# Kernel optimization log

Measured on AMD Instinct MI355X. Metric: run time of the kernel, lower is better.

## Reference

```python
import math
import jax, jax.numpy as jnp
from jax import lax

D_MODEL = 1024
BATCH = 4
SEQ = 8192
DEPTH = 2

PLE_DIM = 256
N_EVEN = (DEPTH + 1) // 2
N_ODD = DEPTH // 2

DA_HEADS = 4
DA_HEAD_DIM = 64
DA_V_DIM = 2 * DA_HEAD_DIM
DA_QK_WIDTH = DA_HEADS * 2 * DA_HEAD_DIM
DA_WIDTH = DA_HEADS * DA_V_DIM

HG_HEADS = 4
HG_KDIM = 128
HG_VDIM = 128
HG_KWIDTH = HG_HEADS * HG_KDIM
HG_WIDTH = HG_HEADS * HG_VDIM
HG_CHUNK = 64

DL_HEADS = 16
DL_HEAD_DIM = D_MODEL // DL_HEADS
DL_PAIRS = ((128, 1), (512, 4), (2048, 16))

FFN_DIM = 4 * D_MODEL
ROPE_THETA = 500000.0
ROT_DIM = 64 // 4
ALPHA = (2 * DEPTH) ** 0.25
BETA = (8 * DEPTH) ** -0.25
LN_EPS = 1e-5
Q_BLOCK = 128


def layer_norm(x, g, b):
    xf = x.astype(jnp.float32)
    mu = jnp.mean(xf, -1, keepdims=True)
    var = jnp.mean(jnp.square(xf - mu), -1, keepdims=True)
    return ((xf - mu) * lax.rsqrt(var + LN_EPS) * g + b).astype(x.dtype)


def rms_norm(x, g):
    xf = x.astype(jnp.float32)
    return (xf * lax.rsqrt(jnp.mean(xf * xf, -1, keepdims=True) + LN_EPS) * g).astype(x.dtype)


def rope_tables(seq):
    inv = ROPE_THETA ** (-jnp.arange(0, ROT_DIM, 2, dtype=jnp.float32) / ROT_DIM)
    ang = jnp.arange(seq, dtype=jnp.float32)[:, None] * inv[None, :]
    return jnp.cos(ang), jnp.sin(ang)


def partial_rope(x, cos, sin):
    half = ROT_DIM // 2
    x1, x2, xp = x[..., :half], x[..., half:ROT_DIM], x[..., ROT_DIM:]
    c, s = cos.astype(x.dtype), sin.astype(x.dtype)
    return jnp.concatenate([x1 * c - x2 * s, x1 * s + x2 * c, xp], axis=-1)


def diff_attention(qa, ka, va, lam_params, sub_g, lam_init, cos, sin):
    B, S = qa.shape[:2]
    q = partial_rope(qa.transpose(0, 2, 3, 1, 4), cos, sin) * (DA_HEAD_DIM ** -0.5)
    k = partial_rope(ka.transpose(0, 2, 3, 1, 4), cos, sin)
    v = va.transpose(0, 2, 1, 3)
    lp = lam_params.astype(jnp.float32)
    lam = jnp.exp(jnp.sum(lp[0] * lp[1])) - jnp.exp(jnp.sum(lp[2] * lp[3])) + lam_init
    nb = S // Q_BLOCK
    qb = q.reshape(B, DA_HEADS, 2, nb, Q_BLOCK, DA_HEAD_DIM).transpose(3, 0, 1, 2, 4, 5)
    kpos = jnp.arange(S)

    def block(args):
        qi, i = args
        s = jnp.einsum('bhcqd,bhckd->bhcqk', qi, k).astype(jnp.float32)
        qpos = i * Q_BLOCK + jnp.arange(Q_BLOCK)
        s = jnp.where(kpos[None, :] <= qpos[:, None], s, -jnp.inf)
        pr = jax.nn.softmax(s, axis=-1)
        a = pr[:, :, 0] - lam * pr[:, :, 1]
        return jnp.einsum('bhqk,bhkd->bhqd', a.astype(v.dtype), v)

    o = lax.map(block, (qb, jnp.arange(nb)))
    o = o.transpose(1, 2, 0, 3, 4).reshape(B, DA_HEADS, S, DA_V_DIM)
    o = rms_norm(o, sub_g) * (1.0 - lam_init)
    return o.transpose(0, 2, 1, 3).reshape(B, S, DA_WIDTH)


def hgrn2(hq, hf, hi, hg, lb, out_g):
    B, S, H, dk = hq.shape
    dv = hi.shape[-1]
    f32 = jnp.float32
    q = jax.nn.silu(hq.astype(f32))
    f = lb + (1.0 - lb) * jax.nn.sigmoid(hf.astype(f32))
    kk = 1.0 - f
    logf = jnp.log(f)
    C = HG_CHUNK
    n = S // C

    def chunks(t):
        return t.reshape(B, n, C, H, t.shape[-1]).transpose(1, 0, 3, 2, 4)

    qc, kc, lc, vc = chunks(q), chunks(kk), chunks(logf), chunks(hi.astype(f32))
    b = jnp.cumsum(lc, axis=-2)
    b_last = b[..., C - 1:C, :]
    b_mid = b[..., C // 2 - 1:C // 2, :]
    a = jnp.einsum('nbhtk,nbhsk->nbhts', qc * jnp.exp(b - b_mid), kc * jnp.exp(b_mid - b))
    a = jnp.where(jnp.tril(jnp.ones((C, C), bool)), a, 0.0)
    o_intra = jnp.einsum('nbhts,nbhsv->nbhtv', a, vc)
    q_out = qc * jnp.exp(b)
    k_st = kc * jnp.exp(b_last - b)
    decay = jnp.exp(b_last[..., 0, :])

    def step(state, xs):
        qo, ks, vv, dc = xs
        o_inter = jnp.einsum('bhtk,bhkv->bhtv', qo, state)
        state = dc[..., None] * state + jnp.einsum('bhsk,bhsv->bhkv', ks, vv)
        return state, o_inter

    s0 = jnp.zeros((B, H, dk, dv), f32)
    _, o_inter = lax.scan(step, s0, (q_out, k_st, vc, decay))
    o = (o_intra + o_inter).transpose(1, 0, 3, 2, 4).reshape(B, S, H, dv)
    o = rms_norm(o, out_g) * jax.nn.silu(hg.astype(f32))
    return o.reshape(B, S, H * dv).astype(hi.dtype)


def even_mixer(x, w_in, w_out, lam_params, sub_g, lb, hg_g, lam_init, cos, sin):
    B, S, _ = x.shape
    h = x @ w_in
    sizes = (DA_QK_WIDTH, DA_QK_WIDTH, DA_WIDTH, HG_KWIDTH, HG_KWIDTH, HG_WIDTH, HG_WIDTH)
    cuts = [sum(sizes[:i + 1]) for i in range(len(sizes) - 1)]
    qa, ka, va, hq, hf, hi, hg = jnp.split(h, cuts, axis=-1)
    o_a = diff_attention(qa.reshape(B, S, DA_HEADS, 2, DA_HEAD_DIM),
                         ka.reshape(B, S, DA_HEADS, 2, DA_HEAD_DIM),
                         va.reshape(B, S, DA_HEADS, DA_V_DIM),
                         lam_params, sub_g, lam_init, cos, sin)
    o_b = hgrn2(hq.reshape(B, S, HG_HEADS, HG_KDIM), hf.reshape(B, S, HG_HEADS, HG_KDIM),
                hi.reshape(B, S, HG_HEADS, HG_VDIM), hg.reshape(B, S, HG_HEADS, HG_VDIM),
                lb.reshape(HG_HEADS, HG_KDIM), hg_g)
    return jnp.concatenate([o_a.astype(x.dtype), o_b.astype(x.dtype)], axis=-1) @ w_out


def dilated_branch(q, k, v, dil, span):
    B, H, S, hd = q.shape
    L = S // dil

    def to_res(t):
        return t.reshape(B, H, L, dil, hd).transpose(0, 1, 3, 2, 4)

    blk = span
    nb = -(-L // blk)
    pad = nb * blk - L

    def padl(t, front):
        return jnp.pad(t, ((0, 0), (0, 0), (0, 0), (front, pad), (0, 0)))

    qp = padl(to_res(q), 0).reshape(B, H, dil, nb, blk, hd)
    kp = padl(to_res(k), blk).reshape(B, H, dil, nb + 1, blk, hd)
    vp = padl(to_res(v), blk).reshape(B, H, dil, nb + 1, blk, hd)
    kw = jnp.concatenate([kp[:, :, :, :-1], kp[:, :, :, 1:]], axis=-2)
    vw = jnp.concatenate([vp[:, :, :, :-1], vp[:, :, :, 1:]], axis=-2)
    s = jnp.einsum('bhrnqd,bhrnkd->bhrnqk', qp, kw).astype(jnp.float32)
    a_idx = jnp.arange(blk)[:, None]
    c_idx = jnp.arange(2 * blk)[None, :]
    dist = blk + a_idx - c_idx
    key_idx = (jnp.arange(nb)[:, None, None] - 1) * blk + c_idx[None]
    valid = (dist >= 0)[None] & (dist <= span)[None] & (key_idx >= 0)
    s = jnp.where(valid, s, -jnp.inf)
    m = jnp.max(s, axis=-1, keepdims=True)
    e = jnp.exp(s - m)
    den = jnp.sum(e, axis=-1)
    o = jnp.einsum('bhrnqk,bhrnkd->bhrnqd', e.astype(v.dtype), vw) / den[..., None].astype(v.dtype)
    lse = m[..., 0] + jnp.log(den)
    o = o.reshape(B, H, dil, nb * blk, hd)[:, :, :, :L].transpose(0, 1, 3, 2, 4).reshape(B, H, S, hd)
    lse = lse.reshape(B, H, dil, nb * blk)[..., :L].transpose(0, 1, 3, 2).reshape(B, H, S)
    return o, lse


def odd_mixer(x, w_in, w_out, cos, sin):
    B, S, D = x.shape
    q, k, v = jnp.split(x @ w_in, 3, axis=-1)

    def heads(t):
        return t.reshape(B, S, DL_HEADS, DL_HEAD_DIM).transpose(0, 2, 1, 3)

    q = partial_rope(heads(q), cos, sin) * (DL_HEAD_DIM ** -0.5)
    k = partial_rope(heads(k), cos, sin)
    v = heads(v)
    outs, lses = [], []
    for (w, d) in DL_PAIRS:
        o, lse = dilated_branch(q, k, v, d, w // d)
        outs.append(o)
        lses.append(lse)
    wts = jax.nn.softmax(jnp.stack(lses, axis=0), axis=0)
    o = jnp.einsum('gbhs,gbhsd->bhsd', wts.astype(v.dtype), jnp.stack(outs, axis=0))
    return o.transpose(0, 2, 1, 3).reshape(B, S, D) @ w_out


def setup_inputs(seed: int = 0) -> dict:
    key = jax.random.key(seed)
    ks = jax.random.split(key, 20)
    f32 = jnp.float32

    def nrm(k, shape, s):
        return jax.random.normal(k, shape, f32) * s

    def gain(k, shape):
        return 1.0 + 0.02 * jax.random.normal(k, shape, f32)

    even_in = 2 * DA_QK_WIDTH + DA_WIDTH + 2 * HG_KWIDTH + 2 * HG_WIDTH
    return {
        "x": nrm(ks[0], (BATCH, SEQ, D_MODEL), 1.0),
        "p": nrm(ks[1], (DEPTH, BATCH, SEQ, PLE_DIM), 1.0),
        "ev_w_in": nrm(ks[2], (N_EVEN, D_MODEL, even_in), D_MODEL ** -0.5),
        "ev_w_out": nrm(ks[3], (N_EVEN, DA_WIDTH + HG_WIDTH, D_MODEL), BETA * (DA_WIDTH + HG_WIDTH) ** -0.5),
        "da_lambda": nrm(ks[4], (N_EVEN, 4, DA_HEAD_DIM), 0.1),
        "da_subln_g": gain(ks[5], (N_EVEN, DA_V_DIM)),
        "hg_lb_logits": nrm(ks[6], (N_EVEN + 1, HG_KWIDTH), 0.1),
        "hg_norm_g": gain(ks[7], (N_EVEN, HG_VDIM)),
        "od_w_in": nrm(ks[8], (N_ODD, D_MODEL, 3 * D_MODEL), D_MODEL ** -0.5),
        "od_w_out": nrm(ks[9], (N_ODD, D_MODEL, D_MODEL), BETA * D_MODEL ** -0.5),
        "ln1_g": gain(ks[10], (DEPTH, D_MODEL)),
        "ln1_b": nrm(ks[11], (DEPTH, D_MODEL), 0.02),
        "ffn_w1": nrm(ks[12], (DEPTH, D_MODEL, FFN_DIM), D_MODEL ** -0.5),
        "ffn_w2": nrm(ks[13], (DEPTH, FFN_DIM, D_MODEL), BETA * FFN_DIM ** -0.5),
        "ln2_g": gain(ks[14], (DEPTH, D_MODEL)),
        "ln2_b": nrm(ks[15], (DEPTH, D_MODEL), 0.02),
        "ple_w_proj": nrm(ks[16], (DEPTH, PLE_DIM, D_MODEL), PLE_DIM ** -0.5),
        "ple_w_gate": nrm(ks[17], (DEPTH, D_MODEL, D_MODEL), D_MODEL ** -0.5),
        "ple_norm_g": gain(ks[18], (DEPTH, D_MODEL)),
    }


def reference(x, p, ev_w_in, ev_w_out, da_lambda, da_subln_g, hg_lb_logits, hg_norm_g,
              od_w_in, od_w_out, ln1_g, ln1_b, ffn_w1, ffn_w2, ln2_g, ln2_b,
              ple_w_proj, ple_w_gate, ple_norm_g):
    S = x.shape[1]
    cos, sin = rope_tables(S)
    lb_all = jnp.cumsum(jax.nn.softmax(hg_lb_logits.astype(jnp.float32), axis=0), axis=0)
    for l in range(DEPTH):
        j = l // 2
        if l % 2 == 0:
            lam_init = 0.8 - 0.6 * math.exp(-0.3 * l)
            mix = even_mixer(x, ev_w_in[j], ev_w_out[j], da_lambda[j], da_subln_g[j],
                             lb_all[j], hg_norm_g[j], lam_init, cos, sin)
        else:
            mix = odd_mixer(x, od_w_in[j], od_w_out[j], cos, sin)
        x = layer_norm(ALPHA * x + mix, ln1_g[l], ln1_b[l])
        hdn = jnp.square(jax.nn.relu(x @ ffn_w1[l]))
        x = layer_norm(ALPHA * x + hdn @ ffn_w2[l], ln2_g[l], ln2_b[l])
        e = rms_norm(p[l] @ ple_w_proj[l], ple_norm_g[l])
        x = x + jax.nn.sigmoid(x @ ple_w_gate[l]) * e
    return x
```

## Files before the change

kernel.hip:

```cpp
#include <hip/hip_runtime.h>
#include <hip/hip_cooperative_groups.h>
#include <cstdio>
#include <cstdint>
namespace cg = cooperative_groups;
namespace pg8 {
#define PG8_LAS __attribute__((address_space(3)))
typedef unsigned short bf16_t;
typedef short bf16x8 __attribute__((ext_vector_type(8)));
typedef float f32x4 __attribute__((ext_vector_type(4)));
typedef unsigned u32x4 __attribute__((ext_vector_type(4)));
constexpr int BM = 256, BK = 64, HALF = 128, HTB = HALF * BK * 2  , STAGE_BYTES = 8 * HTB, NXCD = 8, WGM = 8;

__host__ __device__ __forceinline__ int lds_byte(int r, int c) { const int st = (r >> 4) * 2 + (c >> 5), rr = r & 15, cc = c & 31, ob = rr * 64 + cc * 2; return st * 1024 + (ob ^ (((ob >> 9) & 1) << 5)); }
__host__ __device__ __forceinline__ void stage_rc(int b, int& R, int& C) { const int st = b / 1024, sb = b % 1024, swz = sb ^ (((sb >> 9) & 1) << 5); R = (st >> 1) * 16 + swz / 64; C = (st & 1) * 32 + (swz % 64) / 2; }
__host__ __device__ __forceinline__ int perm32(int rho) { const int n = rho >> 4, i = rho & 15; return 8 * (i >> 2) + 4 * n + (i & 3); }

struct Unit { int pm, pn; };
struct Gemm { const bf16_t* A; const bf16_t* Bt; int M, N, K; };

struct StaticOrder {
    int nM, nN, nwg, G, c;
    __host__ __device__ void init(int M, int N, int G_, int c_) { nM = M / BM; nN = N / BM; nwg = nM * nN; G = G_; c = c_; }
    __host__ __device__ bool next(int i, Unit& u) const {
        const long L = (long)i * G + c; if (L >= nwg) return false;
// ... 141 lines not shown
            const float sgn = fq == 0 ? -1.f : 1.f; const int lane = fq * 16 + fr;
            const int fqc = fq & 1;
#pragma unroll
            for (int ai = 0; ai < 2; ++ai)
#pragma unroll
                for (int m = 0; m < 4; ++m) {
                    const int pos = (row0 + ai * HALF + m * 16) & 8191;
                    const float* cp = cs + pos * 8;
#pragma unroll
                    for (int n = 0; n < 2; ++n) {
                        const f32x4 cv = *(const f32x4*)(cp + 4 * n), sv = *(const f32x4*)(cp + 65536 + 4 * n);
#pragma unroll
                        for (int bj = 0; bj < 2; ++bj)
#pragma unroll
                            for (int e = 0; e < 4; ++e) {
                                const float v = acc[ai][bj][m][n][e]; const float pv = shx(v, 16, lane);
                                const float nv = v * cv[e] + sgn * pv * sv[e];
                                acc[ai][bj][m][n][e] = (fq < 2) ? nv : v;
                            }
                        asm volatile("" ::: "memory");
                    }
                }
            (void)fqc;
        }
        if (st) {
            float muv[2][4], rsv[2][4];
#pragma unroll
            for (int ai = 0; ai < 2; ++ai)
#pragma unroll
                for (int m = 0; m < 4; ++m) { const int row = row0 + ai * HALF + m * 16; const f32x2 sv = *(const f32x2*)(st + 2 * row); muv[ai][m] = sv.x; rsv[ai][m] = sv.y; }
#pragma unroll
            for (int ai = 0; ai < 2; ++ai)
#pragma unroll
                for (int m = 0; m < 4; ++m) { const float mu = muv[ai][m] * (1.f / 1024.f); rsv[ai][m] = 1.0f / sqrtf(rsv[ai][m] * (1.f / 1024.f) - mu * mu + 1e-5f); muv[ai][m] = mu; }
#pragma unroll
            for (int bj = 0; bj < 2; ++bj) {
                const f32x4 c1a = *(const f32x4*)(c1 + col0 + bj * HALF), c1b = *(const f32x4*)(c1 + col0 + bj * HALF + 4), c2a = *(const f32x4*)(c2 + col0 + bj * HALF), c2b = *(const f32x4*)(c2 + col0 + bj * HALF + 4);
#pragma unroll
                for (int ai = 0; ai < 2; ++ai)
#pragma unroll
                    for (int m = 0; m < 4; ++m) { const float mu = muv[ai][m], rstd = rsv[ai][m];
                        acc[ai][bj][m][0] = (acc[ai][bj][m][0] - mu * c1a) * rstd + c2a; acc[ai][bj][m][1] = (acc[ai][bj][m][1] - mu * c1b) * rstd + c2b; }
            }
        }
        const float sc = (colt < scale_cols) ? QSCALE : 1.f;
#pragma unroll
        for (int ai = 0; ai < 2; ++ai)
#pragma unroll
            for (int m = 0; m < 4; ++m) { bf16_t* rowp = O + (size_t)(row0 + ai * HALF + m * 16) * ldc + col0;
#pragma unroll
                for (int bj = 0; bj < 2; ++bj) { f32x4 v0 = acc[ai][bj][m][0], v1 = acc[ai][bj][m][1];
                    if (act == 1) {
#pragma unroll
                        for (int e = 0; e < 4; ++e) { float a = fmaxf(v0[e], 0.f), b = fmaxf(v1[e], 0.f); v0[e] = a * a; v1[e] = b * b; } }
                    v0 = v0 * sc; v1 = v1 * sc; u32x4 w; w.x = cvt_pk_bf16(v0[0], v0[1]); w.y = cvt_pk_bf16(v0[2], v0[3]); w.z = cvt_pk_bf16(v1[0], v1[1]); w.w = cvt_pk_bf16(v1[2], v1[3]);
                    *(u32x4*)(rowp + bj * HALF) = w; } }
    }
};
struct EpiResid {
    static constexpr bool PERM = false, AFTER_DRAIN = false;
    const bf16_t* xinb; bf16_t* outb; const float* st_in; const float* g; const float* b; float* st_out;
    __device__ __forceinline__ void operator()(f32x4 (&acc)[2][2][4][2], const Unit& u, int wr, int wc, int fr, int fq) const {
        typedef unsigned u32x2v __attribute__((ext_vector_type(2)));
        { int ln_; asm volatile("v_mbcnt_lo_u32_b32 %0, -1, 0\n\tv_mbcnt_hi_u32_b32 %0, -1, %0" : "=v"(ln_)); fr = ln_ & 15; fq = ln_ >> 4; }
        const int lane = fq * 16 + fr;
        const int col0 = u.pn * BM + wc * 32 + 4 * fq;
        f32x4 gv[2][2], bv[2][2];
        if (st_in) {
#pragma unroll
            for (int bj = 0; bj < 2; ++bj)
#pragma unroll
                for (int n = 0; n < 2; ++n) { gv[bj][n] = *(const f32x4*)(g + col0 + bj * HALF + n * 16); bv[bj][n] = *(const f32x4*)(b + col0 + bj * HALF + n * 16); } }
#pragma unroll
        for (int ai = 0; ai < 2; ++ai) {
            const int rowa = u.pm * BM + ai * HALF + wr * 64 + fr;
            float mu[4], rstd[4];
            u32x2v xw[4][2][2];
#pragma unroll
            for (int m = 0; m < 4; ++m)
#pragma unroll
                for (int bj = 0; bj < 2; ++bj)
#pragma unroll
                    for (int n = 0; n < 2; ++n) xw[m][bj][n] = *(const u32x2v*)(xinb + (size_t)(rowa + m * 16) * 1024 + col0 + bj * HALF + n * 16);
#pragma unroll
            for (int m = 0; m < 4; ++m) { mu[m] = 0.f; rstd[m] = 1.f;
                if (st_in) { const f32x2 sv = *(const f32x2*)(st_in + 2 * (rowa + m * 16)); mu[m] = sv.x * (1.f / 1024.f); rstd[m] = 1.0f / sqrtf(sv.y * (1.f / 1024.f) - mu[m] * mu[m] + 1e-5f); } }
#pragma unroll
            for (int m = 0; m < 4; ++m) { const int row = rowa + m * 16; const size_t off = (size_t)row * 1024 + col0;
                float s1 = 0.f, s2 = 0.f;
#pragma unroll
                for (int bj = 0; bj < 2; ++bj)
#pragma unroll
                    for (int n = 0; n < 2; ++n) { const size_t o2 = off + bj * HALF + n * 16;
                        const u32x2v w0 = xw[m][bj][n]; f32x4 x1 = {__uint_as_float(w0.x << 16), __uint_as_float(w0.x & 0xffff0000u), __uint_as_float(w0.y << 16), __uint_as_float(w0.y & 0xffff0000u)};
                        if (st_in) x1 = (x1 - mu[m]) * rstd[m] * gv[bj][n] + bv[bj][n];
                        const f32x4 y = x1 * 1.4142135623730951f + acc[ai][bj][m][n];
                        u32x2v w; w.x = cvt_pk_bf16(y[0], y[1]); w.y = cvt_pk_bf16(y[2], y[3]); *(u32x2v*)(outb + o2) = w;
                        s1 += (y[0] + y[1]) + (y[2] + y[3]); s2 += (y[0] * y[0] + y[1] * y[1]) + (y[2] * y[2] + y[3] * y[3]); }
                s1 += shx(s1, 16, lane); s1 += shx(s1, 32, lane); s2 += shx(s2, 16, lane); s2 += shx(s2, 32, lane);
                if (fq == 0) { atomicAdd(st_out + 2 * row, s1); atomicAdd(st_out + 2 * row + 1, s2); } }
            asm volatile("" ::: "memory");
        }
    }
};
struct EpiE {
    static constexpr bool PERM = true, AFTER_DRAIN = false;
    bf16_t* O; float* rowss;
    __device__ __forceinline__ void operator()(f32x4 (&acc)[2][2][4][2], const Unit& u, int wr, int wc, int fr, int fq) const {
        { int ln_; asm volatile("v_mbcnt_lo_u32_b32 %0, -1, 0\n\tv_mbcnt_hi_u32_b32 %0, -1, %0" : "=v"(ln_)); fr = ln_ & 15; fq = ln_ >> 4; }
        const int row0 = u.pm * BM + wr * 64 + fr; const int col0 = u.pn * BM + wc * 32 + 8 * fq; const int lane = fq * 16 + fr;
#pragma unroll
        for (int ai = 0; ai < 2; ++ai)
#pragma unroll
            for (int m = 0; m < 4; ++m) { const int row = row0 + ai * HALF + m * 16; bf16_t* rowp = O + (size_t)row * 1024 + col0; float ss = 0.f;
#pragma unroll
                for (int bj = 0; bj < 2; ++bj) { const f32x4 v0 = acc[ai][bj][m][0], v1 = acc[ai][bj][m][1];
                    ss += (v0[0] * v0[0] + v0[1] * v0[1]) + (v0[2] * v0[2] + v0[3] * v0[3]) + (v1[0] * v1[0] + v1[1] * v1[1]) + (v1[2] * v1[2] + v1[3] * v1[3]);
                    u32x4 w; w.x = cvt_pk_bf16(v0[0], v0[1]); w.y = cvt_pk_bf16(v0[2], v0[3]); w.z = cvt_pk_bf16(v1[0], v1[1]); w.w = cvt_pk_bf16(v1[2], v1[3]);
                    *(u32x4*)(rowp + bj * HALF) = w; }
                ss += shx(ss, 16, lane); ss += shx(ss, 32, lane);
                if (fq == 0) atomicAdd(rowss + row, ss); }
    }
};
struct EpiGate {
    static constexpr bool PERM = false, AFTER_DRAIN = false;
    float* x; const bf16_t* yb; const float* st; const float* g2; const float* b2; const float* c1; const float* c2; const bf16_t* E; const float* rowss; const float* gp; bf16_t* xb;
    __device__ __forceinline__ void operator()(f32x4 (&acc)[2][2][4][2], const Unit& u, int wr, int wc, int fr, int fq) const {
        typedef unsigned u32x2v __attribute__((ext_vector_type(2)));
        { int ln_; asm volatile("v_mbcnt_lo_u32_b32 %0, -1, 0\n\tv_mbcnt_hi_u32_b32 %0, -1, %0" : "=v"(ln_)); fr = ln_ & 15; fq = ln_ >> 4; }
        const int col0 = u.pn * BM + wc * 32 + 4 * fq;
#pragma unroll
        for (int ai = 0; ai < 2; ++ai)
#pragma unroll
        for (int mp = 0; mp < 2; ++mp) {
            const int rowa = u.pm * BM + ai * HALF + wr * 64 + mp * 32 + fr;
            const bf16_t* ybp = yb + (size_t)rowa * 1024 + col0; const bf16_t* ep = E + (size_t)rowa * 1024 + col0;
            u32x2v yw[2][2][2], ew[2][2][2]; float mu[2], rstd[2], rs[2];
#pragma unroll
            for (int m = 0; m < 2; ++m)
#pragma unroll
                for (int bj = 0; bj < 2; ++bj)
#pragma unroll
                    for (int n = 0; n < 2; ++n) { const int o2 = m * 16 * 1024 + bj * HALF + n * 16; yw[m][bj][n] = *(const u32x2v*)(ybp + o2); ew[m][bj][n] = *(const u32x2v*)(ep + o2); }
#pragma unroll
            for (int m = 0; m < 2; ++m) { const int row = rowa + m * 16; const f32x2 sv = *(const f32x2*)(st + 2 * row); rs[m] = rowss[row]; mu[m] = sv.x; rstd[m] = sv.y; }
#pragma unroll
            for (int m = 0; m < 2; ++m) { rs[m] = 1.0f / sqrtf(rs[m] * (1.0f / 1024.0f) + 1e-5f); mu[m] *= (1.f / 1024.f); rstd[m] = 1.0f / sqrtf(rstd[m] * (1.f / 1024.f) - mu[m] * mu[m] + 1e-5f); }
#pragma unroll
            for (int bj = 0; bj < 2; ++bj)
#pragma unroll
                for (int n = 0; n < 2; ++n) { const int c = col0 + bj * HALF + n * 16;
                    const f32x4 gv = *(const f32x4*)(gp + c), g2v = *(const f32x4*)(g2 + c), b2v = *(const f32x4*)(b2 + c), c1v = *(const f32x4*)(c1 + c), c2v = *(const f32x4*)(c2 + c);
#pragma unroll
                    for (int m = 0; m < 2; ++m) { const size_t o2 = (size_t)(rowa + m * 16) * 1024 + c;
                        const u32x2v w0 = yw[m][bj][n], ev = ew[m][bj][n];
                        const f32x4 yv = {__uint_as_float(w0.x << 16), __uint_as_float(w0.x & 0xffff0000u), __uint_as_float(w0.y << 16), __uint_as_float(w0.y & 0xffff0000u)};
                        const f32x4 ef = {__uint_as_float(ev.x << 16), __uint_as_float(ev.x & 0xffff0000u), __uint_as_float(ev.y << 16), __uint_as_float(ev.y & 0xffff0000u)};
                        const f32x4 xv = (yv - mu[m]) * rstd[m] * g2v + b2v;
                        const f32x4 a = (acc[ai][bj][2 * mp + m][n] - mu[m] * c1v) * rstd[m] + c2v; f32x4 o;
#pragma unroll
                        for (int e = 0; e < 4; ++e) o[e] = xv[e] + ef[e] * rs[m] * gv[e] / (1.f + __expf(-a[e]));
                        if (x) *(f32x4*)(x + o2) = o;
                        if (xb) { u32x2v w; w.x = cvt_pk_bf16(o[0], o[1]); w.y = cvt_pk_bf16(o[2], o[3]); *(u32x2v*)(xb + o2) = w; } } }
            asm volatile("" ::: "memory");
        }
    }
};
}
#define PG8_SP2 true
#define PG8_ALIGN true
#include <hip/hip_bf16.h>
#include <cmath>
namespace attn_body {
using bf16=__hip_bfloat16;
using bf16x8=__attribute__((ext_vector_type(8)))short;
using s16x4=__attribute__((ext_vector_type(4)))short;
using f32x16=__attribute__((ext_vector_type(16)))float;
using u32x4=__attribute__((ext_vector_type(4)))unsigned;
constexpr int SEQ=8192,D=64,DM=3584,DMO=1024;
constexpr int NW=8,QBLK=32,QB=QBLK*NW,KVBLK=64,NQB=SEQ/QB;
constexpr int ATTN_PITCH=DM, ATTN_UNIT_ROWS=QB;
__device__ __forceinline__ int crow(int r,int hi){return (r&3)+8*(r>>2)+4*hi;}
#define SBAR() __builtin_amdgcn_sched_barrier(0)
__device__ __forceinline__ void cmask(f32x16&p0,f32x16&p1,int jb,int qrel,int hi){
  const float NEG=-INFINITY; int kb=64*jb+4*hi;
  #pragma unroll
  for(int r=0;r<16;++r){int kv=kb+(r&3)+8*(r>>2); if(kv>qrel)p0[r]=NEG; if(kv+32>qrel)p1[r]=NEG;}
}

constexpr int NSLOT=3, SLOTB=8192;
constexpr int LDS_K=0, LDS_V=NSLOT*SLOTB, LDS_WS=2*NSLOT*SLOTB, LDS_OST=LDS_WS+NW*64*4, LDS_BYTES=LDS_OST+NW*4096;
constexpr float C2=0.125f*1.4426950408889634f;
__device__ __forceinline__ void glds16(const void*gsrc,unsigned lds_dst){unsigned keep;
  asm volatile("s_mov_b32 %0, m0\n\ts_mov_b32 m0, %2\n\ts_nop 0\n\tglobal_load_lds_dwordx4 %1, off\n\ts_mov_b32 m0, %0":"=&s"(keep):"v"(gsrc),"s"(lds_dst):"memory");}
// ... 358 lines not shown
#pragma unroll
        for (int e = 0; e < 8; ++e) ss += o[e] * o[e];
        ss += shx(ss, 1, lane); ss += shx(ss, 2, lane); ss += shx(ss, 4, lane); ss += shx(ss, 8, lane);
        const float rs = 1.f / sqrtf(ss * (1.f / 128.f) + LN_EPS);
        v4u w; w.x = pk2(o[0] * rs * gv[0], o[1] * rs * gv[1]); w.y = pk2(o[2] * rs * gv[2], o[3] * rs * gv[3]); w.z = pk2(o[4] * rs * gv[4], o[5] * rs * gv[5]); w.w = pk2(o[6] * rs * gv[6], o[7] * rs * gv[7]);
        *(v4u*)(MIX + (size_t)m * 1024 + h * 128 + d0) = w;
    }
}
namespace hg {
constexpr int P_QA = 272, P_QO = 264, P_TR = 320;
constexpr int O_QA = 0, O_KA = O_QA + 64 * P_QA, O_QO = O_KA + 64 * P_QA, O_KST = O_QO + 64 * P_QO, O_V = O_KST + 64 * P_TR, O_OST = O_V + 64 * P_TR, O_TOT = O_OST + 64 * 132 * 4, O_DEC = O_TOT + 2048, O_END = O_DEC + 512;
static_assert(O_END <= 131072, "hgrn lds");
template <bool OUT>
__device__ __forceinline__ void item(LAS unsigned char* L, const u16* __restrict__ H, int it, const float* __restrict__ lbv, float* Send, float* Drun, const float* __restrict__ outg, u16* MIX, const int tid) {
    const int  lane = tid & 63, w = __builtin_amdgcn_readfirstlane(tid >> 6), r = lane & 31, h = lane >> 5;
    const int tt = w & 1, vt = w >> 1;
    const int bh = it >> 4, run = it & 15, b = bh >> 2, hh = bh & 3;
    const int kd = tid & 127, seg = tid >> 7;
    const size_t row0 = (size_t)b * 8192 + (size_t)run * 512;
    const float lb = lbv[hh * 128 + kd];
    LAS float* TOT = (LAS float*)(L + O_TOT); LAS float* DEC = (LAS float*)(L + O_DEC); LAS float* OST = (LAS float*)(L + O_OST);
    f32x16 S[4];
#pragma unroll
    for (int k = 0; k < 4; ++k) S[k] = f32x16{};
    if (OUT) {
        for (int rp = 0; rp < run; ++rp) { const int ip = bh * 16 + rp;
#pragma unroll
            for (int k = 0; k < 4; ++k)
#pragma unroll
                for (int i = 0; i < 16; ++i) S[k][i] = Drun[ip * 128 + 32 * k + crow(i, h)] * S[k][i] + Send[((((size_t)ip * 4 + vt) * 4 + k) * 16 + i) * 64 + lane];
        }
    }
    float bsum = 0.f;
    for (int ch = 0; ch < 8; ++ch) {
        const size_t rowc = row0 + ch * 64;
        float fg[16], cs[16], hq[16];
#pragma unroll
        for (int i = 0; i < 16; ++i) { const u16* p = H + (rowc + seg * 16 + i) * NIN0 + hh * 128 + kd; fg[i] = bf2f(p[2048]); if (OUT) hq[i] = bf2f(p[1536]); }
#pragma unroll
        for (int n = 0; n < 2; ++n) { const int id = tid + 512 * n, t = id >> 4, c = id & 15;
            const v4u v = *(const v4u*)(H + (rowc + t) * NIN0 + 2560 + hh * 128 + c * 8); *(LAS v4u*)(L + O_V + t * P_TR + c * 16) = v; }
        float runs = 0.f;
#pragma unroll
        for (int i = 0; i < 16; ++i) { const float sg = 1.f / (1.f + __expf(-fg[i])); const float f = lb + (1.f - lb) * sg; fg[i] = (1.f - lb) * (1.f - sg); runs += __logf(f); cs[i] = runs; }
        TOT[seg * 128 + kd] = runs;
        __syncthreads();
        const float t0 = TOT[kd], t1 = TOT[128 + kd], t2 = TOT[256 + kd], t3 = TOT[384 + kd];
        const float off = (seg > 0 ? t0 : 0.f) + (seg > 1 ? t1 : 0.f) + (seg > 2 ? t2 : 0.f);
        const float bmid = t0 + t1, blast = (t0 + t1) + (t2 + t3);
        const float elm = __expf(blast - bmid), em = __expf(bmid);
#pragma unroll
        for (int i = 0; i < 16; ++i) {
            const int t = seg * 16 + i; const float bi = off + cs[i];
            const float e1 = __expf(bi - bmid), e2 = __expf(bmid - bi); const float kk = fg[i];
            *(LAS u16*)(L + O_KST + t * P_TR + kd * 2) = (u16)f2bf(kk * e2 * elm);
            if (OUT) { const float q = hq[i] / (1.f + __expf(-hq[i]));
                *(LAS u16*)(L + O_QA + t * P_QA + kd * 2) = (u16)f2bf(q * e1);
                *(LAS u16*)(L + O_KA + t * P_QA + kd * 2) = (u16)f2bf(kk * e2);
                *(LAS u16*)(L + O_QO + t * P_QO + kd * 2) = (u16)f2bf(q * e1 * em); }
        }
        if (seg == 0) { DEC[kd] = __expf(blast); bsum += blast; }
        __syncthreads();
        if (OUT) {
            f32x16 acc = f32x16{};
            for (int st = 0; st <= tt; ++st) {
                f32x16 X = f32x16{};
#pragma unroll
                for (int ks = 0; ks < 8; ++ks) { const bf16x8 a = *(LAS bf16x8*)(L + O_KA + (32 * st + r) * P_QA + (16 * ks + 8 * h) * 2); const bf16x8 bq = *(LAS bf16x8*)(L + O_QA + (32 * tt + r) * P_QA + (16 * ks + 8 * h) * 2); X = MFMA32(a, bq, X); }
                if (st == tt) {
#pragma unroll
                    for (int i = 0; i < 16; ++i) if (crow(i, h) > r) X[i] = 0.f; }
#pragma unroll
                for (int s2 = 0; s2 < 2; ++s2) { const bf16x8 pa = pack8(X, 8 * s2); const bf16x8 vf = trfrag(L + O_V, P_TR, 32 * st + 16 * s2 + 4 * h, 8, 32 * vt, lane); acc = MFMA32(pa, vf, acc); }
            }
#pragma unroll
            for (int k = 0; k < 4; ++k)
#pragma unroll
                for (int s2 = 0; s2 < 2; ++s2) {
                    LAS unsigned char* qp = L + O_QO + (32 * tt + r) * P_QO + (32 * k + 16 * s2 + 4 * h) * 2;
                    const s16x4 lo = *(LAS s16x4*)qp, hi = *(LAS s16x4*)(qp + 16);
                    const bf16x8 a2 = (bf16x8){lo[0], lo[1], lo[2], lo[3], hi[0], hi[1], hi[2], hi[3]};
                    acc = MFMA32(a2, pack8(S[k], 8 * s2), acc); }
#pragma unroll
            for (int i = 0; i < 16; ++i) OST[(32 * tt + crow(i, h)) * 132 + 32 * vt + r] = acc[i];
        }
#pragma unroll
        for (int k = 0; k < 4; ++k) {
#pragma unroll
            for (int i = 0; i < 16; ++i) S[k][i] *= DEC[32 * k + crow(i, h)];
#pragma unroll
            for (int ks = 0; ks < 4; ++ks) { const bf16x8 a = trfrag(L + O_KST, P_TR, 16 * ks + 8 * h, 4, 32 * k, lane); const bf16x8 bv = trfrag(L + O_V, P_TR, 16 * ks + 8 * h, 4, 32 * vt, lane); S[k] = MFMA32(a, bv, S[k]); }
        }
        __syncthreads();
        if (OUT) {
            const int t = tid >> 3, c8 = tid & 7; float o[16]; float ss = 0.f;
#pragma unroll
            for (int j = 0; j < 4; ++j) { const f32x4 v = *(LAS f32x4*)(OST + t * 132 + c8 * 16 + 4 * j); o[4 * j] = v[0]; o[4 * j + 1] = v[1]; o[4 * j + 2] = v[2]; o[4 * j + 3] = v[3]; ss += (v[0] * v[0] + v[1] * v[1]) + (v[2] * v[2] + v[3] * v[3]); }
            ss += shx(ss, 1, lane); ss += shx(ss, 2, lane); ss += shx(ss, 4, lane);
            const float rs = 1.f / sqrtf(ss * (1.f / 128.f) + LN_EPS);
            const u16* gp = H + (rowc + t) * NIN0 + 3072 + hh * 128 + c8 * 16; u16* op = MIX + (rowc + t) * 1024 + 512 + hh * 128 + c8 * 16;
#pragma unroll
            for (int j = 0; j < 2; ++j) { const v4u gvv = *(const v4u*)(gp + 8 * j); const unsigned gw_[4] = {gvv.x, gvv.y, gvv.z, gvv.w}; unsigned ow[4];
#pragma unroll
                for (int e = 0; e < 4; ++e) { const float g0 = bflo(gw_[e]), g1 = bfhi(gw_[e]); const int c = 8 * j + 2 * e;
                    const float y0 = o[c] * rs * outg[c8 * 16 + c] * (g0 / (1.f + __expf(-g0))), y1 = o[c + 1] * rs * outg[c8 * 16 + c + 1] * (g1 / (1.f + __expf(-g1)));
                    ow[e] = pk2(y0, y1); }
                *(v4u*)(op + 8 * j) = (v4u){ow[0], ow[1], ow[2], ow[3]}; }
        }
    }
    if (!OUT) {
        if (tt == 0) {
#pragma unroll
            for (int k = 0; k < 4; ++k)
#pragma unroll
                for (int i = 0; i < 16; ++i) Send[((((size_t)it * 4 + vt) * 4 + k) * 16 + i) * 64 + lane] = S[k][i]; }
        if (seg == 0) Drun[it * 128 + kd] = __expf(bsum);
    }
}
}

__device__ __forceinline__ void dil_task(LAS unsigned char* Lw, const u16* __restrict__ QKV, int task, u16* OBg0, u16* OBg1, u16* OBg2, float* LSE, int lane) {
    const int r = lane & 31, h = lane >> 5;
    const int bh = task / 768, rem = task - bh * 768, g = rem >> 8, j = rem & 255;
    const int sh = 2 * g, res = j >> (8 - sh), qt = j & ((256 >> sh) - 1);
    const int b = bh >> 4, hd = bh & 15;
    const size_t rowb = (size_t)b * 8192;
    const int qpos = res + ((32 * qt + r) << sh);
    const u16* qp = QKV + (rowb + qpos) * NIN1 + hd * 64;
    bf16x8 qf[4];
#pragma unroll
    for (int ks = 0; ks < 4; ++ks) qf[ks] = *(const bf16x8*)(qp + 16 * ks + 8 * h);
    f32x16 X[5];
#pragma unroll
    for (int kb = 0; kb < 5; ++kb) {
        int ki = 32 * qt - 128 + 32 * kb + r; ki = ki < 0 ? 0 : ki;
        const u16* kp = QKV + (rowb + res + (ki << sh)) * NIN1 + 1024 + hd * 64;
        X[kb] = f32x16{};
#pragma unroll
// ... 128 lines not shown
#define REP_PRO 1
#endif
#ifndef REP_P1
#define REP_P1 1
#endif
#ifndef REP_HGA
#define REP_HGA 1
#endif
#ifndef REP_HGC
#define REP_HGC 1
#endif
#ifndef REP_CMB
#define REP_CMB 1
#endif
#ifndef REP_DIL
#define REP_DIL 1
#endif
#ifndef REP_MRG
#define REP_MRG 1
#endif
#ifndef REP_P6
#define REP_P6 1
#endif
#ifndef REP_ATT
#define REP_ATT 1
#endif
#ifndef PH_LO
#define PH_LO 0
#endif
#ifndef PH_HI
#define PH_HI 100
#endif
__device__ __forceinline__ int fresh_lane() { int l; asm volatile("v_mbcnt_lo_u32_b32 %0, -1, 0\n\tv_mbcnt_hi_u32_b32 %0, -1, %0" : "=v"(l)); return l; }
__device__ __forceinline__ void grid_bar(unsigned* bar, unsigned target, int wave0) {
    asm volatile("s_waitcnt vmcnt(0) lgkmcnt(0)" ::: "memory");
    __syncthreads();
    if (wave0 == 0) {
        const int ln = fresh_lane();
        if (ln == 0) {
            __builtin_amdgcn_fence(__ATOMIC_RELEASE, "agent");
            asm volatile("s_waitcnt vmcnt(0)" ::: "memory");
            __hip_atomic_fetch_add(bar, 1u, __ATOMIC_RELAXED, __HIP_MEMORY_SCOPE_AGENT);
            while (__hip_atomic_load(bar, __ATOMIC_RELAXED, __HIP_MEMORY_SCOPE_AGENT) < target) __builtin_amdgcn_s_sleep(2);
            __builtin_amdgcn_fence(__ATOMIC_ACQUIRE, "agent");
            asm volatile("s_waitcnt vmcnt(0)" ::: "memory");
        }
    }
    __syncthreads();
}
template <class Epi>
__device__ __forceinline__ void run_gemm(LAS unsigned char* lds, const u16* A, const u16* Bt, int N, int K, const Epi& E, int tid) {
    asm volatile("" : "+v"(tid));
    pg8::Gemm g{A, Bt, MTOK, N, K}; pg8::StaticOrder S; S.init(MTOK, N, (int)gridDim.x, (int)blockIdx.x);
    pg8::gemm_phase<Epi, pg8::StaticOrder, PG8_ALIGN, PG8_SP2>(lds, g, S, E, tid);
}
__global__ void __launch_bounds__(512, 2) fwd_kernel(Args A) {
    extern __shared__ __attribute__((aligned(16))) unsigned char lds_raw[];
    LAS unsigned char* lds = (LAS unsigned char*)lds_raw;
    cg::grid_group grid = cg::this_grid();
    const int wave0 = __builtin_amdgcn_readfirstlane((int)threadIdx.x >> 6);
#define tid0 (wave0 * 64 + fresh_lane())
    const int G = gridDim.x, bx = blockIdx.x;
    const int vcu = (G % 8 == 0) ? (bx % 8) * (G / 8) + bx / 8 : bx;
    const int NGW = G * 8;
#define PHASE_IDS() int tid = tid0; asm volatile("" : "+v"(tid)); const int lane = tid & 63, wave = __builtin_amdgcn_readfirstlane(tid >> 6), gw = bx * 8 + wave; (void)lane; (void)gw;
    unsigned char* ws = A.ws;
    float* rowss0 = (float*)(ws + WS_ROWSS); float* stats0 = (float*)(ws + WS_STATS); const float* cvec0 = (const float*)(ws + WS_CVEC); const float* lbv = (const float*)(ws + WS_MISC); const float* cs = (const float*)(ws + WS_CS);
    u16* XB = (u16*)(ws + WS_XB); u16* MIX = (u16*)(ws + WS_MIX); u16* HB = (u16*)(ws + WS_HB); u16* AUX = (u16*)(ws + WS_AUX);
    float* HGS = (float*)(ws + WS_HGS); float* HGD = (float*)(ws + WS_HGD); float* LSE = (float*)(ws + WS_LSE); u16* OB1 = (u16*)(ws + WS_OB1);
    float* X = A.out;
    unsigned* barw = (unsigned*)(ws + WS_BAR); unsigned nbar = 0;
#define GSYNC() do { ++nbar; grid_bar(barw, nbar * (unsigned)G, wave0); } while (0)

    for (int rep_ = 0; rep_ < REP_PRO; ++rep_) { { PHASE_IDS(); prologue(A, lds, gw, NGW, wave, lane); } }
    grid.sync();

    for (int l = 0; l < 2; ++l) {
        const u16* Ain = (l == 0) ? XB : (const u16*)X;
        if (l == 0) {
            for (int rep_ = 0; rep_ < REP_P1; ++rep_) { { pg8::EpiStore E{HB, NIN0, 0, 1024, 512, cs, nullptr, nullptr, nullptr}; run_gemm(lds, Ain, (const u16*)(ws + WS_WIN0), NIN0, 1024, E, tid0); } }
            GSYNC();
#ifndef NO_HGA
            for (int rep_ = 0; rep_ < REP_HGA; ++rep_) { for (int it = vcu; it < 256; it += G) { PHASE_IDS(); hg::item<false>(lds, HB, it, lbv, HGS, HGD, nullptr, nullptr, tid); } }
#endif
            __syncthreads();
            for (int rep_ = 0; rep_ < REP_ATT; ++rep_)
            for (int i = 0; i < 2048; ++i) {
                int tidA = tid0; asm volatile("" : "+v"(tidA));
                int pair, qb;
                if (G == 256) { if (i >= 8) break; const int s = vcu & 3, k = 7 - i; pair = vcu >> 2; qb = 4 * k + ((k & 1) ? 3 - s : s); }
                else { const int u = vcu + i * G; if (u >= 2048) break; pair = u >> 5; qb = 31 - (u & 31); }
                const int b = pair >> 4, vh = pair & 15, hh = vh >> 2, c = (vh >> 1) & 1, half = vh & 1;
#ifndef NO_ATTN
                attn_body::attn_unit<8>(b, (2 * hh + c) * 64, 512 + (2 * hh + c) * 64, 1024 + hh * 128 + half * 64, vh * 64, qb,
                                        (const attn_body::bf16*)HB, (const attn_body::bf16*)HB, (const attn_body::bf16*)HB, (attn_body::bf16*)AUX, (char*)lds_raw, tidA);
#endif
            }
            GSYNC();
#ifndef NO_HGC
            for (int rep_ = 0; rep_ < REP_HGC; ++rep_) { for (int it = vcu; it < 256; it += G) { PHASE_IDS(); hg::item<true>(lds, HB, it, lbv, HGS, HGD, A.hg_norm_g, MIX, tid); } }
#endif
            for (int rep_ = 0; rep_ < REP_CMB; ++rep_) { { PHASE_IDS(); diff_combine(AUX, MIX, A.da_lambda, A.da_subln_g, gw, NGW, lane); } }
            GSYNC();
        } else {
            { pg8::EpiStore E{HB, NIN1, 0, 2048, 1024, cs, nullptr, nullptr, nullptr}; run_gemm(lds, Ain, (const u16*)(ws + WS_WIN1), NIN1, 1024, E, tid0); }
            GSYNC();
#ifndef NO_DIL
            for (int rep_ = 0; rep_ < REP_DIL; ++rep_) { { PHASE_IDS(); dl::phase(lds, HB, AUX, OB1, XB, LSE, vcu, G, tid); } }
// ... 4 lines not shown
        }
        float* rowss = rowss0 + (size_t)l * MTOK; float* st1 = stats0 + (size_t)(2 * l) * MTOK * 2; float* st2 = stats0 + (size_t)(2 * l + 1) * MTOK * 2; const float* cv = cvec0 + l * 10240;
        { PHASE_IDS(); p_rows(A.p + (size_t)l * MTOK * PLE, AUX, gw, NGW, lane); }
        { pg8::EpiResid E{Ain, XB, nullptr, nullptr, nullptr, st1}; run_gemm(lds, MIX, (const u16*)(ws + (l == 0 ? WS_WOUT0 : WS_WOUT1)), 1024, 1024, E, tid0); }
        GSYNC();
        for (int rep_ = 0; rep_ < REP_P6; ++rep_) { pg8::EpiStore E{HB, FFD, 1, 0, 0, cs, st1, cv, cv + 4096}; run_gemm(lds, XB, (const u16*)(ws + WS_W1 + l * 8 * MiB), FFD, 1024, E, tid0); }
        { pg8::EpiE E{MIX, rowss}; run_gemm(lds, AUX, (const u16*)(ws + WS_WP + l * (MiB / 2)), 1024, PLE, E, tid0); }
        GSYNC();
#ifdef PROBE_FFN2
        { pg8::EpiStore E{AUX, 1024, 0, 0, 0, cs, nullptr, nullptr, nullptr}; run_gemm(lds, HB, (const u16*)(ws + WS_W2 + l * 8 * MiB), 1024, FFD, E, tid0); }
#endif
        { pg8::EpiResid E{XB, XB, st1, A.ln1_g + l * 1024, A.ln1_b + l * 1024, st2}; run_gemm(lds, HB, (const u16*)(ws + WS_W2 + l * 8 * MiB), 1024, FFD, E, tid0); }
        GSYNC();
        { pg8::EpiGate E{l == 0 ? (float*)nullptr : X, XB, st2, A.ln2_g + l * 1024, A.ln2_b + l * 1024, cv + 8192, cv + 9216, MIX, rowss, A.ple_norm_g + l * 1024, l == 0 ? (u16*)X : (u16*)nullptr}; run_gemm(lds, XB, (const u16*)(ws + WS_WG + l * 2 * MiB), 1024, 1024, E, tid0); }
        if (l == 0) GSYNC();
    }
#ifdef PROBE_BARS
    for (int i = 0; i < PROBE_BARS; ++i) GSYNC();
#endif
}

extern "C" void kernel_launch(void* const* d_in, const int* in_sizes, int n_in, void* d_out, int out_size, void* d_ws, size_t ws_size, hipStream_t stream) {
    static int grid = 0;
    if (grid == 0) {
        if (n_in != 19 || out_size != MTOK * DMODEL || ws_size < WS_END) { fprintf(stderr, "kernel_launch: unexpected shapes (n_in %d, out %d, ws %zu)\n", n_in, out_size, ws_size); grid = -1; return; }
        int dev = 0, cus = 0, per_cu = 0;
        if (hipGetDevice(&dev) != hipSuccess || hipDeviceGetAttribute(&cus, hipDeviceAttributeMultiprocessorCount, dev) != hipSuccess) { grid = -1; return; }
        if (hipFuncSetAttribute((const void*)fwd_kernel, hipFuncAttributeMaxDynamicSharedMemorySize, LDS_BYTES) != hipSuccess) { fprintf(stderr, "kernel_launch: hipFuncSetAttribute failed\n"); grid = -1; return; }
        if (hipOccupancyMaxActiveBlocksPerMultiprocessor(&per_cu, (const void*)fwd_kernel, 512, LDS_BYTES) != hipSuccess || per_cu < 1) { fprintf(stderr, "kernel_launch: occupancy query says %d\n", per_cu); per_cu = 1; }
        (void)hipGetLastError();
        grid = cus * per_cu;
    }
    if (grid < 0) return;
    if (hipMemsetAsync((char*)d_ws, 0, WS_BAR + 256, stream) != hipSuccess) { fprintf(stderr, "kernel_launch: memset failed\n"); return; }
    Args a{};
    const float** f = (const float**)&a;
    for (int i = 0; i < 19; ++i) f[i] = (const float*)d_in[i];
    a.out = (float*)d_out; a.ws = (unsigned char*)d_ws;
    void* args[] = {&a};
    hipError_t e = hipLaunchCooperativeKernel((const void*)fwd_kernel, dim3(grid), dim3(512), args, LDS_BYTES, stream);
    if (e != hipSuccess) fprintf(stderr, "cooperative launch failed: %s (grid %d)\n", hipGetErrorString(e), grid);
}
```

Baseline: 3.493 ms.

## Hierarchical per-XCD grid barrier, fast rsq/rcp intrinsics, prefetch HGRN chunk loads

Replaces the flat global-counter grid barrier with a two-level barrier. Workgroups first count on a per-XCD counter, then one leader per XCD joins a global counter and releases its local group, which cuts contention on a single atomic. It also swaps 1/sqrtf and divisions for the rsq/rcp hardware intrinsics in the LayerNorm, RMSNorm and sigmoid epilogues. In the HGRN recurrence it prefetches the next chunk's gate, query and value loads into registers before the current chunk is processed. The approximate intrinsics slightly change numerics, and the barrier relies on reading the XCC id via s_getreg and on a larger zeroed workspace.

```diff
diff --git a/kernel.hip b/kernel.hip
--- a/kernel.hip
+++ b/kernel.hip
@@ -197,7 +197,7 @@
 #pragma unroll
             for (int ai = 0; ai < 2; ++ai)
 #pragma unroll
-                for (int m = 0; m < 4; ++m) { const float mu = muv[ai][m] * (1.f / 1024.f); rsv[ai][m] = 1.0f / sqrtf(rsv[ai][m] * (1.f / 1024.f) - mu * mu + 1e-5f); muv[ai][m] = mu; }
+                for (int m = 0; m < 4; ++m) { const float mu = muv[ai][m] * (1.f / 1024.f); rsv[ai][m] = __builtin_amdgcn_rsqf(rsv[ai][m] * (1.f / 1024.f) - mu * mu + 1e-5f); muv[ai][m] = mu; }
 #pragma unroll
             for (int bj = 0; bj < 2; ++bj) {
                 const f32x4 c1a = *(const f32x4*)(c1 + col0 + bj * HALF), c1b = *(const f32x4*)(c1 + col0 + bj * HALF + 4), c2a = *(const f32x4*)(c2 + col0 + bj * HALF), c2b = *(const f32x4*)(c2 + col0 + bj * HALF + 4);
@@ -249,7 +249,7 @@
                     for (int n = 0; n < 2; ++n) xw[m][bj][n] = *(const u32x2v*)(xinb + (size_t)(rowa + m * 16) * 1024 + col0 + bj * HALF + n * 16);
 #pragma unroll
             for (int m = 0; m < 4; ++m) { mu[m] = 0.f; rstd[m] = 1.f;
-                if (st_in) { const f32x2 sv = *(const f32x2*)(st_in + 2 * (rowa + m * 16)); mu[m] = sv.x * (1.f / 1024.f); rstd[m] = 1.0f / sqrtf(sv.y * (1.f / 1024.f) - mu[m] * mu[m] + 1e-5f); } }
+                if (st_in) { const f32x2 sv = *(const f32x2*)(st_in + 2 * (rowa + m * 16)); mu[m] = sv.x * (1.f / 1024.f); rstd[m] = __builtin_amdgcn_rsqf(sv.y * (1.f / 1024.f) - mu[m] * mu[m] + 1e-5f); } }
 #pragma unroll
             for (int m = 0; m < 4; ++m) { const int row = rowa + m * 16; const size_t off = (size_t)row * 1024 + col0;
                 float s1 = 0.f, s2 = 0.f;
@@ -310,7 +310,7 @@
 #pragma unroll
             for (int m = 0; m < 2; ++m) { const int row = rowa + m * 16; const f32x2 sv = *(const f32x2*)(st + 2 * row); rs[m] = rowss[row]; mu[m] = sv.x; rstd[m] = sv.y; }
 #pragma unroll
-            for (int m = 0; m < 2; ++m) { rs[m] = 1.0f / sqrtf(rs[m] * (1.0f / 1024.0f) + 1e-5f); mu[m] *= (1.f / 1024.f); rstd[m] = 1.0f / sqrtf(rstd[m] * (1.f / 1024.f) - mu[m] * mu[m] + 1e-5f); }
+            for (int m = 0; m < 2; ++m) { rs[m] = __builtin_amdgcn_rsqf(rs[m] * (1.0f / 1024.0f) + 1e-5f); mu[m] *= (1.f / 1024.f); rstd[m] = __builtin_amdgcn_rsqf(rstd[m] * (1.f / 1024.f) - mu[m] * mu[m] + 1e-5f); }
 #pragma unroll
             for (int bj = 0; bj < 2; ++bj)
 #pragma unroll
@@ -324,7 +324,7 @@
                         const f32x4 xv = (yv - mu[m]) * rstd[m] * g2v + b2v;
                         const f32x4 a = (acc[ai][bj][2 * mp + m][n] - mu[m] * c1v) * rstd[m] + c2v; f32x4 o;
 #pragma unroll
-                        for (int e = 0; e < 4; ++e) o[e] = xv[e] + ef[e] * rs[m] * gv[e] / (1.f + __expf(-a[e]));
+                        for (int e = 0; e < 4; ++e) o[e] = xv[e] + ef[e] * rs[m] * gv[e] * __builtin_amdgcn_rcpf(1.f + __expf(-a[e]));
                         if (x) *(f32x4*)(x + o2) = o;
                         if (xb) { u32x2v w; w.x = cvt_pk_bf16(o[0], o[1]); w.y = cvt_pk_bf16(o[2], o[3]); *(u32x2v*)(xb + o2) = w; } } }
             asm volatile("" ::: "memory");
@@ -749,17 +749,21 @@
         }
     }
     float bsum = 0.f;
+    u16 nf[16], nq[16]; v4u nv[2];
+#define HG_ISSUE(rowc_) do { _Pragma("unroll") for (int i = 0; i < 16; ++i) { const u16* p = H + ((rowc_) + seg * 16 + i) * NIN0 + hh * 128 + kd; nf[i] = p[2048]; if (OUT) nq[i] = p[1536]; } \
+        _Pragma("unroll") for (int n = 0; n < 2; ++n) { const int id = tid + 512 * n, t = id >> 4, c = id & 15; nv[n] = *(const v4u*)(H + ((rowc_) + t) * NIN0 + 2560 + hh * 128 + c * 8); } } while (0)
+    HG_ISSUE(row0);
     for (int ch = 0; ch < 8; ++ch) {
         const size_t rowc = row0 + ch * 64;
         float fg[16], cs[16], hq[16];
 #pragma unroll
-        for (int i = 0; i < 16; ++i) { const u16* p = H + (rowc + seg * 16 + i) * NIN0 + hh * 128 + kd; fg[i] = bf2f(p[2048]); if (OUT) hq[i] = bf2f(p[1536]); }
-#pragma unroll
-        for (int n = 0; n < 2; ++n) { const int id = tid + 512 * n, t = id >> 4, c = id & 15;
-            const v4u v = *(const v4u*)(H + (rowc + t) * NIN0 + 2560 + hh * 128 + c * 8); *(LAS v4u*)(L + O_V + t * P_TR + c * 16) = v; }
+        for (int i = 0; i < 16; ++i) { fg[i] = bf2f(nf[i]); if (OUT) hq[i] = bf2f(nq[i]); }
+#pragma unroll
+        for (int n = 0; n < 2; ++n) { const int id = tid + 512 * n, t = id >> 4, c = id & 15; *(LAS v4u*)(L + O_V + t * P_TR + c * 16) = nv[n]; }
+        if (ch + 1 < 8) HG_ISSUE(rowc + 64);
         float runs = 0.f;
 #pragma unroll
-        for (int i = 0; i < 16; ++i) { const float sg = 1.f / (1.f + __expf(-fg[i])); const float f = lb + (1.f - lb) * sg; fg[i] = (1.f - lb) * (1.f - sg); runs += __logf(f); cs[i] = runs; }
+        for (int i = 0; i < 16; ++i) { const float sg = __builtin_amdgcn_rcpf(1.f + __expf(-fg[i])); const float f = lb + (1.f - lb) * sg; fg[i] = (1.f - lb) * (1.f - sg); runs += __logf(f); cs[i] = runs; }
         TOT[seg * 128 + kd] = runs;
         __syncthreads();
         const float t0 = TOT[kd], t1 = TOT[128 + kd], t2 = TOT[256 + kd], t3 = TOT[384 + kd];
@@ -769,9 +773,9 @@
 #pragma unroll
         for (int i = 0; i < 16; ++i) {
             const int t = seg * 16 + i; const float bi = off + cs[i];
-            const float e1 = __expf(bi - bmid), e2 = __expf(bmid - bi); const float kk = fg[i];
+            const float e1 = __expf(bi - bmid), e2 = __builtin_amdgcn_rcpf(e1); const float kk = fg[i];
             *(LAS u16*)(L + O_KST + t * P_TR + kd * 2) = (u16)f2bf(kk * e2 * elm);
-            if (OUT) { const float q = hq[i] / (1.f + __expf(-hq[i]));
+            if (OUT) { const float q = hq[i] * __builtin_amdgcn_rcpf(1.f + __expf(-hq[i]));
                 *(LAS u16*)(L + O_QA + t * P_QA + kd * 2) = (u16)f2bf(q * e1);
                 *(LAS u16*)(L + O_KA + t * P_QA + kd * 2) = (u16)f2bf(kk * e2);
                 *(LAS u16*)(L + O_QO + t * P_QO + kd * 2) = (u16)f2bf(q * e1 * em); }
@@ -814,13 +818,13 @@
 #pragma unroll
             for (int j = 0; j < 4; ++j) { const f32x4 v = *(LAS f32x4*)(OST + t * 132 + c8 * 16 + 4 * j); o[4 * j] = v[0]; o[4 * j + 1] = v[1]; o[4 * j + 2] = v[2]; o[4 * j + 3] = v[3]; ss += (v[0] * v[0] + v[1] * v[1]) + (v[2] * v[2] + v[3] * v[3]); }
             ss += shx(ss, 1, lane); ss += shx(ss, 2, lane); ss += shx(ss, 4, lane);
-            const float rs = 1.f / sqrtf(ss * (1.f / 128.f) + LN_EPS);
+            const float rs = __builtin_amdgcn_rsqf(ss * (1.f / 128.f) + LN_EPS);
             const u16* gp = H + (rowc + t) * NIN0 + 3072 + hh * 128 + c8 * 16; u16* op = MIX + (rowc + t) * 1024 + 512 + hh * 128 + c8 * 16;
 #pragma unroll
             for (int j = 0; j < 2; ++j) { const v4u gvv = *(const v4u*)(gp + 8 * j); const unsigned gw_[4] = {gvv.x, gvv.y, gvv.z, gvv.w}; unsigned ow[4];
 #pragma unroll
                 for (int e = 0; e < 4; ++e) { const float g0 = bflo(gw_[e]), g1 = bfhi(gw_[e]); const int c = 8 * j + 2 * e;
-                    const float y0 = o[c] * rs * outg[c8 * 16 + c] * (g0 / (1.f + __expf(-g0))), y1 = o[c + 1] * rs * outg[c8 * 16 + c + 1] * (g1 / (1.f + __expf(-g1)));
+                    const float y0 = o[c] * rs * outg[c8 * 16 + c] * (g0 * __builtin_amdgcn_rcpf(1.f + __expf(-g0))), y1 = o[c + 1] * rs * outg[c8 * 16 + c + 1] * (g1 * __builtin_amdgcn_rcpf(1.f + __expf(-g1)));
                     ow[e] = pk2(y0, y1); }
                 *(v4u*)(op + 8 * j) = (v4u){ow[0], ow[1], ow[2], ow[3]}; }
         }
@@ -1015,18 +1019,30 @@
 #define PH_HI 100
 #endif
 __device__ __forceinline__ int fresh_lane() { int l; asm volatile("v_mbcnt_lo_u32_b32 %0, -1, 0\n\tv_mbcnt_hi_u32_b32 %0, -1, %0" : "=v"(l)); return l; }
-__device__ __forceinline__ void grid_bar(unsigned* bar, unsigned target, int wave0) {
+__device__ __forceinline__ unsigned xcc_id() { return (unsigned)__builtin_amdgcn_s_getreg((3 << 11) | 20) & 0xFu; }
+__device__ __forceinline__ unsigned bar_ld(unsigned* p) { return __hip_atomic_load(p, __ATOMIC_RELAXED, __HIP_MEMORY_SCOPE_AGENT); }
+__device__ __forceinline__ unsigned bar_add(unsigned* p) { return __hip_atomic_fetch_add(p, 1u, __ATOMIC_RELAXED, __HIP_MEMORY_SCOPE_AGENT); }
+__device__ __forceinline__ void grid_bar(unsigned* bar, unsigned k, unsigned x, unsigned nloc, unsigned nx, int wave0) {
     asm volatile("s_waitcnt vmcnt(0) lgkmcnt(0)" ::: "memory");
     __syncthreads();
     if (wave0 == 0) {
         const int ln = fresh_lane();
         if (ln == 0) {
-            __builtin_amdgcn_fence(__ATOMIC_RELEASE, "agent");
-            asm volatile("s_waitcnt vmcnt(0)" ::: "memory");
-            __hip_atomic_fetch_add(bar, 1u, __ATOMIC_RELAXED, __HIP_MEMORY_SCOPE_AGENT);
-            while (__hip_atomic_load(bar, __ATOMIC_RELAXED, __HIP_MEMORY_SCOPE_AGENT) < target) __builtin_amdgcn_s_sleep(2);
-            __builtin_amdgcn_fence(__ATOMIC_ACQUIRE, "agent");
-            asm volatile("s_waitcnt vmcnt(0)" ::: "memory");
+            const unsigned old = bar_add(&bar[1024 + 64 * x]);
+            if (old + 1u == k * nloc) {
+                __builtin_amdgcn_fence(__ATOMIC_RELEASE, "agent");
+                asm volatile("s_waitcnt vmcnt(0)" ::: "memory");
+                const unsigned og = bar_add(&bar[3072]);
+                if (og + 1u == k * nx) bar_add(&bar[3136]);
+                else while (bar_ld(&bar[3136]) < k) __builtin_amdgcn_s_sleep(1);
+                __builtin_amdgcn_fence(__ATOMIC_ACQUIRE, "agent");
+                bar_add(&bar[2048 + 64 * x]);
+                asm volatile("s_waitcnt vmcnt(0)" ::: "memory");
+            } else {
+                while (bar_ld(&bar[2048 + 64 * x]) < k) __builtin_amdgcn_s_sleep(1);
+                __builtin_amdgcn_fence(__ATOMIC_ACQUIRE, "agent");
+                asm volatile("s_waitcnt vmcnt(0)" ::: "memory");
+            }
         }
     }
     __syncthreads();
@@ -1053,10 +1069,17 @@
     float* HGS = (float*)(ws + WS_HGS); float* HGD = (float*)(ws + WS_HGD); float* LSE = (float*)(ws + WS_LSE); u16* OB1 = (u16*)(ws + WS_OB1);
     float* X = A.out;
     unsigned* barw = (unsigned*)(ws + WS_BAR); unsigned nbar = 0;
-#define GSYNC() do { ++nbar; grid_bar(barw, nbar * (unsigned)G, wave0); } while (0)
+    const unsigned myx = xcc_id();
+    if (threadIdx.x == 0) bar_add(&barw[64 * myx]);
+    unsigned nloc = 1, nxc = 1;
+#define GSYNC() do { ++nbar; grid_bar(barw, nbar, myx, nloc, nxc, wave0); } while (0)
 
     for (int rep_ = 0; rep_ < REP_PRO; ++rep_) { { PHASE_IDS(); prologue(A, lds, gw, NGW, wave, lane); } }
     grid.sync();
+    { unsigned cnt = 0, mine = 0;
+#pragma unroll
+      for (unsigned jx = 0; jx < 16; ++jx) { const unsigned c = bar_ld(&barw[64 * jx]); cnt += (c > 0u) ? 1u : 0u; mine = (jx == myx) ? c : mine; }
+      nloc = (unsigned)__builtin_amdgcn_readfirstlane((int)mine); nxc = (unsigned)__builtin_amdgcn_readfirstlane((int)cnt); }
 
     for (int l = 0; l < 2; ++l) {
         const u16* Ain = (l == 0) ? XB : (const u16*)X;
@@ -1127,7 +1150,7 @@
         grid = cus * per_cu;
     }
     if (grid < 0) return;
-    if (hipMemsetAsync((char*)d_ws, 0, WS_BAR + 256, stream) != hipSuccess) { fprintf(stderr, "kernel_launch: memset failed\n"); return; }
+    if (hipMemsetAsync((char*)d_ws, 0, WS_BAR + 16384, stream) != hipSuccess) { fprintf(stderr, "kernel_launch: memset failed\n"); return; }
     Args a{};
     const float** f = (const float**)&a;
     for (int i = 0; i < 19; ++i) f[i] = (const float*)d_in[i];
```

Measured after the change: 3.168 ms. 9.3% less time.
